# Kernel optimization log

Hardware: AMD Instinct MI355X
Metric: run time of the kernel (lower is better)

## Reference

```python
import numpy as np
import jax
import jax.numpy as jnp
from jax import lax

D_MODEL = 4096
BATCH = 1
SEQ = 16384
DEPTH = 2

GRID_W = 64
CTX_LEN = 256
EPS = 1e-6
ROPE_BASE = 10000.0
NEG = -1e30
BLOCK = 128

W_GROUP = D_MODEL // 4
D_MIX = 4 * W_GROUP

LRU_W = W_GROUP
LRU_BLOCKS = 8
LRU_BS = LRU_W // LRU_BLOCKS
LRU_CONV = 4
LRU_C = 8.0

SWA_HEADS = 8
SWA_KV_HEADS = 2
SWA_HD = W_GROUP // SWA_HEADS
SWA_WINDOW = 128

MLA_HEADS = 8
MLA_NOPE = 128
MLA_ROPE = 64
MLA_V = W_GROUP // MLA_HEADS
MLA_Q_RANK = 768
MLA_KV_RANK = 256

ML_HEADS = 8
ML_HD = W_GROUP // ML_HEADS
ML_CHUNK = 128

IN_SIZES = (LRU_W, LRU_W,
            SWA_HEADS * SWA_HD, SWA_KV_HEADS * SWA_HD, SWA_KV_HEADS * SWA_HD, W_GROUP,
            MLA_Q_RANK, MLA_KV_RANK, MLA_ROPE, W_GROUP,
            W_GROUP, W_GROUP, W_GROUP, W_GROUP, 4 * ML_HEADS, W_GROUP)
N_IN = sum(IN_SIZES)


def rms_norm(x, g):
    xf = x.astype(jnp.float32)
    y = xf * lax.rsqrt(jnp.mean(xf * xf, axis=-1, keepdims=True) + EPS)
    return (y * g.astype(jnp.float32)).astype(x.dtype)


def split_cols(p):
    return jnp.split(p, np.cumsum(IN_SIZES)[:-1].tolist(), axis=-1)


def grid_positions(n_tok):
    rows = n_tok // GRID_W
    row = jnp.repeat(jnp.arange(rows, dtype=jnp.int32), GRID_W)
    col = jnp.tile(jnp.arange(GRID_W, dtype=jnp.int32), rows)
    return row, col


def rope_1d(x, pos):
    half = x.shape[-1] // 2
    freqs = jnp.power(ROPE_BASE, -jnp.arange(half, dtype=jnp.float32) / half)
    ang = pos.astype(jnp.float32)[:, None] * freqs[None, :]
    cos, sin = jnp.cos(ang), jnp.sin(ang)
    xf = x.astype(jnp.float32)
    x1, x2 = xf[..., :half], xf[..., half:]
    return jnp.concatenate([x1 * cos - x2 * sin, x2 * cos + x1 * sin], axis=-1).astype(x.dtype)


def rope_2d(x, row, col):
    h = x.shape[-1] // 2
    return jnp.concatenate([rope_1d(x[..., :h], row), rope_1d(x[..., h:], col)], axis=-1)


def centred_conv(x, w, b):
    k_w = w.shape[0]
    left = k_w // 2
    right = k_w - 1 - left
    t = x.shape[1]
    xp = jnp.pad(x, ((0, 0), (left, right), (0, 0)))
    out = b
    for j in range(k_w):
        out = out + xp[:, j:j + t, :] * w[j]
    return out


def block_diag(u, w, b):
    bsz, t, _ = u.shape
    ub = u.reshape(bsz, t, LRU_BLOCKS, LRU_BS)
    y = jnp.einsum('btnk,nkj->btnj', ub, w.astype(jnp.float32)).reshape(bsz, t, LRU_W)
    return y + b.astype(jnp.float32)


def rglru_coeffs(u, lam, wa, ba, wx, bx):
    r = jax.nn.sigmoid(block_diag(u, wa, ba))
    i = jax.nn.sigmoid(block_diag(u, wx, bx))
    log_a = -LRU_C * r * jax.nn.softplus(-lam.astype(jnp.float32))
    a = jnp.exp(log_a)
    return a, jnp.sqrt(-jnp.expm1(2.0 * log_a)) * (i * u)


def linear_scan(a, b, h0, reverse):
    idx = -1 if reverse else 0
    b = b.at[:, idx].add(a[:, idx] * h0)

    def combine(left, right):
        a_l, b_l = left
        a_r, b_r = right
        return a_l * a_r, a_r * b_l + b_r

    return lax.associative_scan(combine, (a, b), reverse=reverse, axis=1)[1]


def rglru_mixer(u, uc, conv_w, conv_b, lam, wa, ba, wx, bx, need_ctx):
    u = centred_conv(u, conv_w, conv_b).astype(jnp.float32)
    uc = centred_conv(uc, conv_w, conv_b).astype(jnp.float32)
    zero = jnp.zeros((u.shape[0], LRU_W), jnp.float32)
    ys, ycs = [], []
    for d in range(2):
        rev = d == 1
        a_c, b_c = rglru_coeffs(uc, lam[d], wa[d], ba[d], wx[d], bx[d])
        h_c = linear_scan(a_c, b_c, zero, rev)
        h0 = h_c[:, 0] if rev else h_c[:, -1]
        a, b = rglru_coeffs(u, lam[d], wa[d], ba[d], wx[d], bx[d])
        ys.append(linear_scan(a, b, h0, rev))
        ycs.append(h_c)
    y = ys[0] + ys[1]
    yc = ycs[0] + ycs[1] if need_ctx else None
    return y, yc


def swa_mixer(q, k, v, qc, kc, vc, sink, row, col, need_ctx):
    bsz, s, _ = q.shape
    grp = SWA_HEADS // SWA_KV_HEADS
    nblk = s // BLOCK
    scale = SWA_HD ** -0.5

    def heads_q(t):
        return t.reshape(bsz, t.shape[1], SWA_KV_HEADS, grp, SWA_HD).transpose(0, 2, 3, 1, 4)

    def heads_kv(t):
        return t.reshape(bsz, t.shape[1], SWA_KV_HEADS, SWA_HD).transpose(0, 2, 1, 3)

    ql = rope_2d(heads_q(q), row, col)
    kl = rope_2d(heads_kv(k), row, col)
    vl = heads_kv(v)
    kcx, vcx = heads_kv(kc), heads_kv(vc)
    n_ctx = kcx.shape[2]
    sink_l = sink.reshape(SWA_KV_HEADS, grp).astype(jnp.float32)

    def band(t):
        tp = jnp.pad(t, ((0, 0), (0, 0), (BLOCK, BLOCK), (0, 0)))
        tb = tp.reshape(bsz, SWA_KV_HEADS, nblk + 2, BLOCK, SWA_HD)
        return jnp.concatenate([tb[:, :, :-2], tb[:, :, 1:-1], tb[:, :, 2:]], axis=3)

    kw, vw = band(kl), band(vl)
    qb = ql.reshape(bsz, SWA_KV_HEADS, grp, nblk, BLOCK, SWA_HD)
    qi = jnp.arange(nblk)[:, None] * BLOCK + jnp.arange(BLOCK)[None, :]
    kj = (jnp.arange(nblk)[:, None] - 1) * BLOCK + jnp.arange(3 * BLOCK)[None, :]
    valid = ((jnp.abs(qi[:, :, None] - kj[:, None, :]) <= SWA_WINDOW)
             & (kj[:, None, :] >= 0) & (kj[:, None, :] < s))
    s_loc = jnp.einsum('bkgnqd,bkntd->bkgnqt', qb, kw).astype(jnp.float32) * scale
    s_loc = jnp.where(valid, s_loc, NEG)
    s_ctx = jnp.einsum('bkgnqd,bkcd->bkgnqc', qb, kcx).astype(jnp.float32) * scale
    s_sink = jnp.broadcast_to(sink_l[None, :, :, None, None, None], s_ctx.shape[:-1] + (1,))
    p = jax.nn.softmax(jnp.concatenate([s_loc, s_ctx, s_sink], axis=-1), axis=-1).astype(vl.dtype)
    t3 = 3 * BLOCK
    o = (jnp.einsum('bkgnqt,bkntd->bkgnqd', p[..., :t3], vw)
         + jnp.einsum('bkgnqc,bkcd->bkgnqd', p[..., t3:t3 + n_ctx], vcx))
    y = o.reshape(bsz, SWA_KV_HEADS, grp, s, SWA_HD).transpose(0, 3, 1, 2, 4).reshape(bsz, s, SWA_HEADS * SWA_HD)
    yc = None
    if need_ctx:
        qcx = heads_q(qc)
        sc = jnp.einsum('bkgqd,bkcd->bkgqc', qcx, kcx).astype(jnp.float32) * scale
        sc_sink = jnp.broadcast_to(sink_l[None, :, :, None, None], sc.shape[:-1] + (1,))
        pc = jax.nn.softmax(jnp.concatenate([sc, sc_sink], axis=-1), axis=-1).astype(vcx.dtype)
        oc = jnp.einsum('bkgqc,bkcd->bkgqd', pc[..., :n_ctx], vcx)
        yc = oc.transpose(0, 3, 1, 2, 4).reshape(bsz, n_ctx, SWA_HEADS * SWA_HD)
    return y, yc


def mla_mixer(cq, ckv, kr, cqc, ckvc, krc, q_norm, w_uq, kv_norm, w_ukv, row, col, need_ctx):
    bsz, s, _ = cq.shape
    nh = MLA_HEADS
    scale = (MLA_NOPE + MLA_ROPE) ** -0.5

    def q_heads(c_):
        t = c_.shape[1]
        qf = (rms_norm(c_, q_norm) @ w_uq).reshape(bsz, t, nh, MLA_NOPE + MLA_ROPE).transpose(0, 2, 1, 3)
        return qf[..., :MLA_NOPE], qf[..., MLA_NOPE:]

    def kv_heads(c_):
        t = c_.shape[1]
        kv = (rms_norm(c_, kv_norm) @ w_ukv).reshape(bsz, t, nh, MLA_NOPE + MLA_V).transpose(0, 2, 1, 3)
        return kv[..., :MLA_NOPE], kv[..., MLA_NOPE:]

    qn, qr = q_heads(cq)
    qr = rope_2d(qr, row, col)
    kn, vl = kv_heads(ckv)
    krl = rope_2d(kr, row, col)
    knc, vcx = kv_heads(ckvc)
    k_nope = jnp.concatenate([kn, knc], axis=2)
    v_all = jnp.concatenate([vl, vcx], axis=2)
    k_rope = jnp.concatenate([krl, krc], axis=1)

    def attend(blk):
        qn_b, qr_b = blk
        sc = (jnp.einsum('bhqd,bhkd->bhqk', qn_b, k_nope)
              + jnp.einsum('bhqd,bkd->bhqk', qr_b, k_rope)).astype(jnp.float32) * scale
        p = jax.nn.softmax(sc, axis=-1).astype(v_all.dtype)
        return jnp.einsum('bhqk,bhkd->bhqd', p, v_all)

    nblk = s // BLOCK

    def to_blocks(t):
        return t.reshape(bsz, nh, nblk, BLOCK, t.shape[-1]).transpose(2, 0, 1, 3, 4)

    o = lax.map(attend, (to_blocks(qn), to_blocks(qr)))
    y = o.transpose(1, 0, 3, 2, 4).reshape(bsz, s, nh * MLA_V)
    yc = None
    if need_ctx:
        qnc, qrc = q_heads(cqc)
        sc = (jnp.einsum('bhqd,bhkd->bhqk', qnc, knc)
              + jnp.einsum('bhqd,bkd->bhqk', qrc, krc)).astype(jnp.float32) * scale
        pc = jax.nn.softmax(sc, axis=-1).astype(vcx.dtype)
        oc = jnp.einsum('bhqk,bhkd->bhqd', pc, vcx)
        yc = oc.transpose(0, 2, 1, 3).reshape(bsz, oc.shape[2], nh * MLA_V)
    return y, yc


def mlstm_chunked(q, k, v, ig, lf, state):
    c0, n0, m0 = state
    bsz, nh, t, d = q.shape
    nc = t // ML_CHUNK

    def chunks(z):
        return z.reshape((bsz, nh, nc, ML_CHUNK) + z.shape[3:])

    qc, kc, vc, igc, lfc = chunks(q), chunks(k), chunks(v), chunks(ig), chunks(lf)
    b = jnp.cumsum(lfc, axis=-1)
    g = b[..., -1]
    w_log = g[..., None] - b + igc
    m_loc = jnp.max(w_log, axis=-1)
    w = jnp.exp(w_log - m_loc[..., None])
    c_loc = jnp.einsum('bhnl,bhnld,bhnle->bhnde', w, kc, vc)
    n_loc = jnp.einsum('bhnl,bhnld->bhnd', w, kc)

    def step(carry, inp):
        c_, n_, m_ = carry
        g_, m_l, c_l, n_l = inp
        m_new = jnp.maximum(g_ + m_, m_l)
        a = jnp.exp(g_ + m_ - m_new)
        e = jnp.exp(m_l - m_new)
        new = (a[..., None, None] * c_ + e[..., None, None] * c_l,
# ... rest of the reference not shown
```

## Files before the change

### kernel.hip

```cpp
#include <hip/hip_runtime.h>
#include <cstdio>
#include <cstdint>
#include <cmath>

#define LAS __attribute__((address_space(3)))
typedef unsigned short bf16_t;
typedef short bf16x8 __attribute__((ext_vector_type(8)));
typedef short s16x4 __attribute__((ext_vector_type(4)));
typedef float f32x2 __attribute__((ext_vector_type(2)));
typedef float f32x4 __attribute__((ext_vector_type(4)));
typedef float f32x16 __attribute__((ext_vector_type(16)));
typedef unsigned u32x2 __attribute__((ext_vector_type(2)));
typedef unsigned u32x4 __attribute__((ext_vector_type(4)));
typedef unsigned int u32x4v __attribute__((__vector_size__(16)));

constexpr int DM = 4096, SEQ = 16384, CTX = 256, T = SEQ + CTX  , DEPTH = 2;
constexpr int NIN = 11872;
constexpr int PW = 11776;
constexpr int NPAD = 12032;
constexpr int NCH = T / 128;
constexpr int S_LRU_U = 0, S_LRU_G = 1024, S_SWA_Q = 2048, S_SWA_K = 3072, S_SWA_V = 3328, S_SWA_G = 3584, S_CQ = 4608, S_CKV = 5376,
              S_MLA_G = 5632, S_ML_Q = 6656, S_ML_K = 7680, S_ML_V = 8704, S_ML_O = 9728, S_ML_G = 10752, S_MISC = 11776;
constexpr int O_LRU_U = 0, O_LRU_G = 1024, O_SWA_Q = 2048, O_SWA_K = 3072, O_SWA_V = 3328, O_SWA_G = 3584, O_CQ = 4608, O_CKV = 5376, O_KR = 5632,
              O_MLA_G = 5696, O_ML_Q = 6720, O_ML_K = 7744, O_ML_V = 8768, O_ML_O = 9792, O_ML_GT = 10816, O_ML_G = 10848;
// ... 490 lines not shown
        __syncthreads(); \
        bf16_t* dp_ = (D).dp; const int itn_ = (ITN); \
        if (itn_ < NB_ALL) { (D) = big_item(F, itn_, q, kp); TLOAD(D, V0, V1); }       \
        _Pragma("unroll") for (int j = 0; j < 4; ++j) { const int kc = (c8 + 8 * j) * 4; \
            u32x4 w; w.x = tile[sr * 129 + kc]; w.y = tile[sr * 129 + kc + 1]; w.z = tile[sr * 129 + kc + 2]; w.w = tile[sr * 129 + kc + 3]; \
            *(u32x4*)(dp_ + (size_t)sr * DM + 2 * kc) = w; } \
        __syncthreads(); } while (0)
__device__ __forceinline__ void big_transposes(const Frame& F) {
    LAS unsigned* tile = (LAS unsigned*)(F.lds + LDS_RING);
    const int q = F.tid & 15, kp = F.tid >> 4, sr = F.tid >> 3, c8 = F.tid & 7;
    int it = F.bid; if (it >= NB_ALL) return;
    TDesc da = big_item(F, it, q, kp), db = da; f32x4 a0[4], a1[4], b0[4], b1[4];
    TLOAD(da, a0, a1);
    const bool hasb = it + F.G < NB_ALL;
    if (hasb) { db = big_item(F, it + F.G, q, kp); TLOAD(db, b0, b1); }
    for (; it < NB_ALL; it += 2 * F.G) {
        TSTEP(da, a0, a1, it + 2 * F.G);
        if (it + F.G < NB_ALL) TSTEP(db, b0, b1, it + 3 * F.G);
    }
}
#undef TLOAD
#undef TSTEP

__device__ __forceinline__ void p0_prologue(const Frame& F) {
    if (F.bid == 0) rope_tables(F);
    for (int it = F.bid; it < 768; it += F.G) mod_item(F, it);
    REP(14) big_transposes(F);
    constexpr int N_UQ = 24 * 3, N_UKV = 32, N_LRU = 32 * 4, N_L = N_UQ + N_UKV + N_LRU;
    for (int it = F.bid; it < 2 * N_L; it += F.G) {
        const int l = it / N_L; int r = it - l * N_L;
        if (r < N_UQ) { transpose_item<256>(F, F.w_uq + (size_t)l * 768 * 1536, 1536, 768, WSP(bf16_t, WS_WUQ) + (size_t)l * 1536 * 768, F.q_norm + l * 768, CmUq(), (r / 3) * 64, (r % 3) * 256); continue; }
        r -= N_UQ;
        if (r < N_UKV) { transpose_item<256>(F, F.w_ukv + (size_t)l * 256 * 2048, 2048, 256, WSP(bf16_t, WS_WUKV) + (size_t)l * 2048 * 256, F.kv_norm + l * 256, CmId(), r * 64, 0); continue; }
        r -= N_UKV;
        { const int mat = r >> 2, q = r & 3, gate = mat >> 4, db = mat & 15;
          const float* src = (gate ? F.wx : F.wa) + ((size_t)l * 16 + db) * 16384;
          bf16_t* dst = WSP(bf16_t, WS_LRUW) + (((size_t)l * 2 + (db >> 3)) * 2 + gate) * 8 * 16384 + (size_t)(db & 7) * 16384;
          transpose_item<64>(F, src, 128, 128, dst, nullptr, CmId(), (q >> 1) * 64, (q & 1) * 64); }
    }
}

__device__ __forceinline__ float wave_sum(float v) {
#pragma unroll
    for (int o = 32; o >= 1; o >>= 1) v += __shfl_xor(v, o);
    return v;
}
typedef unsigned int u32x2v __attribute__((__vector_size__(8)));
__device__ __forceinline__ __amdgpu_buffer_rsrc_t mk_rsrc(const void* p, size_t bytes) { return __builtin_amdgcn_make_buffer_rsrc((void*)p, (short)0, (int)bytes, 0x00020000); }
__device__ __forceinline__ f32x4 bld_f4(__amdgpu_buffer_rsrc_t r, unsigned vo, unsigned so) { const u32x4v v = __builtin_amdgcn_raw_buffer_load_b128(r, (int)vo, (int)so, 0); return __builtin_bit_cast(f32x4, v); }
__device__ __forceinline__ u32x2 bld_u2(__amdgpu_buffer_rsrc_t r, unsigned vo, unsigned so) { const u32x2v v = __builtin_amdgcn_raw_buffer_load_b64(r, (int)vo, (int)so, 0); return __builtin_bit_cast(u32x2, v); }
__device__ __forceinline__ void bst_f4(__amdgpu_buffer_rsrc_t r, unsigned vo, unsigned so, f32x4 x) { __builtin_amdgcn_raw_buffer_store_b128(__builtin_bit_cast(u32x4v, x), r, (int)vo, (int)so, 0); }
__device__ __forceinline__ void bst_u2(__amdgpu_buffer_rsrc_t r, unsigned vo, unsigned so, u32x2 x) { __builtin_amdgcn_raw_buffer_store_b64(__builtin_bit_cast(u32x2v, x), r, (int)vo, (int)so, 0); }
__device__ __forceinline__ void norm_phase(const Frame& F, int l, int row_lo, int row_hi, int blk0, int nblk) {
    if (F.bid < blk0 || F.bid >= blk0 + nblk) return;
    const float* MOD = WSP(float, WS_MOD);
    const __amdgpu_buffer_rsrc_t rZ = mk_rsrc(WSP(bf16_t, WS_Z), (size_t)T * DM * 2), rH = mk_rsrc(WSP(bf16_t, WS_H), (size_t)T * DM * 2);
    const __amdgpu_buffer_rsrc_t rXC = mk_rsrc(WSP(float, WS_XC), (size_t)CTX * DM * 4), rOut = mk_rsrc(F.out, (size_t)SEQ * DM * 4);
    const __amdgpu_buffer_rsrc_t rX = mk_rsrc(F.x, (size_t)SEQ * DM * 4), rCtx = mk_rsrc(F.ctx, (size_t)CTX * DM * 4);
    const unsigned vo = (unsigned)F.lane * 16u, vo2 = (unsigned)F.lane * 8u;
    LAS float* tab = (LAS float*)(F.lds + LDS_RING);
    { const int v_lo = (l == 0) ? 0 : (row_lo < CTX ? 1 : 0), v_hi = (l == 0) ? 1 : v_lo;
      for (int v = v_lo; v <= v_hi; ++v)
#pragma unroll
          for (int k = 0; k < 2; ++k) { const int c = (F.tid + NTHR * k) * 4;
              if (l < 2) { const f32x4 gp = *(const f32x4*)(F.g_pre + l * DM + c), sc = *(const f32x4*)(MOD + (size_t)(l * 2 + v) * 12288 + DM + c), sh = *(const f32x4*)(MOD + (size_t)(l * 2 + v) * 12288 + c);
                  *(LAS f32x4*)(tab + (v * 3 + 0) * DM + c) = gp * (sc + 1.f); *(LAS f32x4*)(tab + (v * 3 + 1) * DM + c) = sh; }
              if (l >= 1) { const f32x4 gt = *(const f32x4*)(MOD + (size_t)((l - 1) * 2 + v) * 12288 + 2 * DM + c), gq = *(const f32x4*)(F.g_post + (l - 1) * DM + c);
                  *(LAS f32x4*)(tab + (v * 3 + 2) * DM + c) = gt * gq; } } }
    __syncthreads();
    for (int row = row_lo + (F.bid - blk0) * NWAVE + F.wave; row < row_hi; row += nblk * NWAVE) {
        const bool is_ctx = row < CTX;
        const unsigned rr = (unsigned)(is_ctx ? row : row - CTX) * (unsigned)(DM * 4);
        const LAS float* tv = tab + (is_ctx ? 3 : 0) * DM + F.lane * 4;
        f32x4 xv[16];
        if (l <= 1) {
#pragma unroll
            for (int i = 0; i < 16; ++i) xv[i] = is_ctx ? bld_f4(rCtx, vo, rr + i * 1024u) : bld_f4(rX, vo, rr + i * 1024u);
        } else {
#pragma unroll
            for (int i = 0; i < 16; ++i) { if (is_ctx) xv[i] = bld_f4(rXC, vo, rr + i * 1024u);
                else { const u32x2 t = bld_u2(rOut, vo2, rr + i * 512u); xv[i] = (f32x4){bflo(t.x), bfhi(t.x), bflo(t.y), bfhi(t.y)}; } }
        }
        if (l >= 1) {
            const float rstd_z = rsqrtf(wave_sum(WSP(float, WS_ST2)[(size_t)row * 64 + F.lane]) * (1.f / DM) + EPS);
            const unsigned zo = (unsigned)row * (unsigned)(DM * 2);
#pragma unroll
            for (int i = 0; i < 16; ++i) {
                const u32x2 zz = bld_u2(rZ, vo2, zo + i * 512u); const f32x4 g4 = *(const LAS f32x4*)(tv + 2 * DM + i * 256);
                xv[i][0] += g4[0] * (bflo(zz.x) * rstd_z); xv[i][1] += g4[1] * (bfhi(zz.x) * rstd_z);
                xv[i][2] += g4[2] * (bflo(zz.y) * rstd_z); xv[i][3] += g4[3] * (bfhi(zz.y) * rstd_z);
                if (is_ctx) bst_f4(rXC, vo, rr + i * 1024u, xv[i]);
                else if (l == 1) { u32x2 w; w.x = cvt_pk_bf16(xv[i][0], xv[i][1]); w.y = cvt_pk_bf16(xv[i][2], xv[i][3]); bst_u2(rOut, vo2, rr + i * 512u, w); }
                else bst_f4(rOut, vo, rr + i * 1024u, xv[i]); }
        }
        if (l < 2) {
            float ss = 0.f;
#pragma unroll
            for (int i = 0; i < 16; ++i) ss += dot4(xv[i]);
            const float rstd = rsqrtf(wave_sum(ss) * (1.f / DM) + EPS);
            const unsigned ho = (unsigned)row * (unsigned)(DM * 2);
#pragma unroll
            for (int i = 0; i < 16; ++i) {
                const f32x4 a4 = *(const LAS f32x4*)(tv + i * 256), b4 = *(const LAS f32x4*)(tv + DM + i * 256);
                const float h0 = xv[i][0] * rstd * a4[0] + b4[0], h1 = xv[i][1] * rstd * a4[1] + b4[1];
                const float h2 = xv[i][2] * rstd * a4[2] + b4[2], h3 = xv[i][3] * rstd * a4[3] + b4[3];
                u32x2 w; w.x = cvt_pk_bf16(h0, h1); w.y = cvt_pk_bf16(h2, h3); bst_u2(rH, vo2, ho + i * 512u, w); }
        }
    }
    __syncthreads();
}

#define SBAR() __builtin_amdgcn_sched_barrier(0)
__device__ __forceinline__ int crow(int r, int hi) { return (r & 3) + 8 * (r >> 2) + 4 * hi; }
__device__ __forceinline__ int v_st(int k, int c) { const int kk = (k & ~0xC) | ((k & 4) << 1) | ((k & 8) >> 1); return ((kk >> 3) * 4 + (c >> 5)) * 512 + ((kk & 7) * 32 + (c & 31)) * 2; }
__device__ __forceinline__ int v_rd_base(int lane) { return ((lane & 3) << 3) | (((lane >> 2) & 3) << 6) | (((lane >> 4) & 1) << 5) | (((lane >> 5) & 1) << 8); }
constexpr int v_rd_off(int d0, int ks, int half) { return d0 * 512 + ks * 4096 + half * 2048; }
template <int OFF> __device__ __forceinline__ s16x4 tr_read(int vb) {
    s16x4 r; asm volatile("ds_read_b64_tr_b16 %0, %1 offset:%2" : "=&v"(r) : "v"(vb), "i"(OFF) : "memory"); return r;
}
template <int S> __device__ __forceinline__ void pv_rd(int vb, s16x4& a, s16x4& b, s16x4& c, s16x4& d) {
    a = tr_read<v_rd_off(S >> 1, 2 * (S & 1), 0)>(vb); b = tr_read<v_rd_off(S >> 1, 2 * (S & 1), 1)>(vb);
    c = tr_read<v_rd_off(S >> 1, 2 * (S & 1) + 1, 0)>(vb); d = tr_read<v_rd_off(S >> 1, 2 * (S & 1) + 1, 1)>(vb);
}
#define PVPK(L, H) (bf16x8){L[0], L[1], L[2], L[3], H[0], H[1], H[2], H[3]}
#define PV_STEP(S, OD, PA, PB, CA, CB, CC, CD, NA, NB, NC, ND_) do { if (S < 7) pv_rd<(S < 7 ? S + 1 : 7)>(vb, NA, NB, NC, ND_); \
    if (S < 7) asm volatile("s_waitcnt lgkmcnt(4)" : "+v"(CA), "+v"(CB), "+v"(CC), "+v"(CD) :: "memory"); else asm volatile("s_waitcnt lgkmcnt(0)" : "+v"(CA), "+v"(CB), "+v"(CC), "+v"(CD) :: "memory"); \
    OD = __builtin_amdgcn_mfma_f32_32x32x16_bf16(PVPK(CA, CB), PA, OD, 0, 0, 0); OD = __builtin_amdgcn_mfma_f32_32x32x16_bf16(PVPK(CC, CD), PB, OD, 0, 0, 0); } while (0)
__device__ __forceinline__ void pv_d0(f32x16* o, int vb, bf16x8 pa0, bf16x8 pa1, bf16x8 pa2, bf16x8 pa3) {
    s16x4 a0, b0, c0, d0, a1, b1, c1, d1;
    pv_rd<0>(vb, a0, b0, c0, d0);
    PV_STEP(0, o[0], pa0, pa1, a0, b0, c0, d0, a1, b1, c1, d1);
    PV_STEP(1, o[0], pa2, pa3, a1, b1, c1, d1, a0, b0, c0, d0);
    PV_STEP(2, o[1], pa0, pa1, a0, b0, c0, d0, a1, b1, c1, d1);
    PV_STEP(3, o[1], pa2, pa3, a1, b1, c1, d1, a0, b0, c0, d0);
    PV_STEP(4, o[2], pa0, pa1, a0, b0, c0, d0, a1, b1, c1, d1);
    PV_STEP(5, o[2], pa2, pa3, a1, b1, c1, d1, a0, b0, c0, d0);
    PV_STEP(6, o[3], pa0, pa1, a0, b0, c0, d0, a1, b1, c1, d1);
    PV_STEP(7, o[3], pa2, pa3, a1, b1, c1, d1, a0, b0, c0, d0);
}
#undef PV_STEP
#undef PVPK
constexpr float THR2 = 11.5415603f;
template <int ABL = 0>
__device__ __forceinline__ void partialSM(f32x16& p0, f32x16& p1, float& m_reg, float& alpha) {
    if (ABL == 1) { alpha = 1.f; return; }
    float pmax = p0[0];
// ... 242 lines not shown
    LAS float* vec = (LAS float*)(WK1 + 128 * TLD);
    const bf16_t* P = WSP(bf16_t, WS_P); const float* G = WSP(float, WS_G);
    const size_t r0 = (size_t)n * 128;
    load_tile128(Kt, P + r0 * PW + S_ML_K + hd * 128, PW, tid); load_tile128(Vt, P + r0 * PW + S_ML_V + hd * 128, PW, tid);
    if (tid < 128) { const float* g = G + (r0 + tid) * 32; vec[tid] = log_sigmoidf_(g[8 + hd]); vec[128 + tid] = g[hd]; vec[256 + tid] = log_sigmoidf_(g[24 + hd]); vec[384 + tid] = g[16 + hd]; }
    __syncthreads();
    if (wave < 2) { const int dir = wave; const MlStats s = ml_cum(vec + dir * 256, vec + dir * 256 + 128, dir, lane);
        const float umax = wave_max(fmaxf(s.u0, s.u1));
        const int t0 = dir == 0 ? 2 * lane : 127 - 2 * lane, t1 = dir == 0 ? 2 * lane + 1 : 126 - 2 * lane;
        vec[512 + dir * 128 + t0] = __expf(s.u0 - umax); vec[512 + dir * 128 + t1] = __expf(s.u1 - umax);
        const float gtot = __shfl(s.cum1, 63);
        if (lane == 0) { float* gm = WSP(float, WS_GM) + ((size_t)n * 16 + dir * 8 + hd) * 2; gm[0] = gtot; gm[1] = gtot + umax; } }
    __syncthreads();
#pragma unroll
    for (int i = 0; i < 4; ++i) { const int idx = tid + NTHR * i, r = idx >> 4, oc = idx & 15; const u32x4 kv = *(const LAS u32x4*)(Kt + r * TLD + oc * 8);
        const float k0 = bflo(kv.x), k1 = bfhi(kv.x), k2 = bflo(kv.y), k3 = bfhi(kv.y), k4 = bflo(kv.z), k5 = bfhi(kv.z), k6 = bflo(kv.w), k7 = bfhi(kv.w);
#pragma unroll
        for (int dir = 0; dir < 2; ++dir) { const float w = vec[512 + dir * 128 + r]; u32x4 o; o.x = cvt_pk_bf16(w * k0, w * k1); o.y = cvt_pk_bf16(w * k2, w * k3); o.z = cvt_pk_bf16(w * k4, w * k5); o.w = cvt_pk_bf16(w * k6, w * k7);
            *(LAS u32x4*)((dir ? WK1 : WK0) + r * TLD + oc * 8) = o; } }
    { const int dir = tid >> 8, d = tid & 127, half = (tid >> 7) & 1; float s_ = 0.f;
#pragma unroll 8
        for (int q = 0; q < 64; ++q) s_ += vec[512 + dir * 128 + half * 64 + q] * bf2f(Kt[(half * 64 + q) * TLD + d]);
        vec[768 + tid] = s_; }
    __syncthreads();
    if (tid < 256) { const int dir = tid >> 7, d = tid & 127; WSP(float, WS_NLOC)[((size_t)n * 16 + dir * 8 + hd) * 128 + d] = vec[768 + dir * 256 + d] + vec[768 + dir * 256 + 128 + d]; }
    const int wr = wave >> 2, wc = wave & 3, li = lane & 15, lq = lane >> 4;
#pragma unroll 1
    for (int dir = 0; dir < 2; ++dir) {
        const LAS bf16_t* WK = dir ? WK1 : WK0;
        f32x4 acc[4][2];
#pragma unroll
        for (int m = 0; m < 4; ++m)
#pragma unroll
            for (int nn = 0; nn < 2; ++nn) acc[m][nn] = (f32x4){0.f, 0.f, 0.f, 0.f};
        TrFrag tk[2][4], tv[2][2];
#define CL_ISSUE(ks, st) do { _Pragma("unroll") for (int m = 0; m < 4; ++m) frag_tr_issue(tk[st][m], WK, TLD, 64 * wr + 16 * m, 32 * (ks), lane); \
            _Pragma("unroll") for (int nn = 0; nn < 2; ++nn) frag_tr_issue_p(tv[st][nn], Vt, TLD, 32 * wc, nn, 32 * (ks), lane); } while (0)
#define CL_MMA(st) do { SBAR(); _Pragma("unroll") for (int m = 0; m < 4; ++m) _Pragma("unroll") for (int nn = 0; nn < 2; ++nn) \
            acc[m][nn] = __builtin_amdgcn_mfma_f32_16x16x32_bf16(TRGET(tv[st][nn]), TRGET(tk[st][m]), acc[m][nn], 0, 0, 0); SBAR(); } while (0)
        CL_ISSUE(0, 0);
        CL_ISSUE(1, 1); LDS_WAIT(12); CL_MMA(0);
        CL_ISSUE(2, 0); LDS_WAIT(12); CL_MMA(1);
        CL_ISSUE(3, 1); LDS_WAIT(12); CL_MMA(0);
        LDS_WAIT(0); CL_MMA(1);
#undef CL_ISSUE
#undef CL_MMA
        bf16_t* CL = WSP(bf16_t, WS_CLOC) + ((size_t)n * 16 + dir * 8 + hd) * 16384;
#pragma unroll
        for (int m = 0; m < 4; ++m) *(u32x4*)(CL + (64 * wr + 16 * m + li) * 128 + 32 * wc + 8 * lq) = pack8(acc[m][0], acc[m][1]);
    }
    __syncthreads();
}

__device__ __forceinline__ void ml_scan(const Frame& F, int gid) {
    const int chain = gid >> 11, q = gid & 2047, dir = chain >> 3;
    const bf16_t* CL = WSP(bf16_t, WS_CLOC); const float* NL = WSP(float, WS_NLOC); const float* GM = WSP(float, WS_GM);
    bf16_t* CI = WSP(bf16_t, WS_CIN); float* NI = WSP(float, WS_NIN); float* MI = WSP(float, WS_MIN);
    f32x4 C0 = {0.f, 0.f, 0.f, 0.f}, C1 = {0.f, 0.f, 0.f, 0.f}, nv = {0.f, 0.f, 0.f, 0.f}; float m = 0.f;
#pragma unroll 13
    for (int s = 0; s < NCH; ++s) {
        const int n = chunk_at(dir, s); const size_t cc = (size_t)n * 16 + chain;
        const u32x4 cl = *(const u32x4*)(CL + cc * 16384 + q * 8);
        const float g = GM[cc * 2], ml = GM[cc * 2 + 1];
        *(u32x4*)(CI + cc * 16384 + q * 8) = pack8(C0, C1);
        if (q == 0) MI[cc] = m;
        const float mnew = fmaxf(g + m, ml), a = __expf(g + m - mnew), e = __expf(ml - mnew);
        if (q < 32) { *(f32x4*)(NI + cc * 128 + q * 4) = nv; const f32x4 nl = *(const f32x4*)(NL + cc * 128 + q * 4); nv = nv * a + nl * e; }
        const f32x4 l0 = {bflo(cl.x), bfhi(cl.x), bflo(cl.y), bfhi(cl.y)}, l1 = {bflo(cl.z), bfhi(cl.z), bflo(cl.w), bfhi(cl.w)};
        C0 = C0 * a + l0 * e; C1 = C1 * a + l1 * e; m = mnew;
    }
}

struct MlPre { bf16x8 q[4], k[4], v[4], c[4]; float g[4], nin, min_; };
__device__ __forceinline__ void ml_pre_issue(MlPre& R, const Frame& F, int item, int tid, int wave, bool live = true) {
    const int hd = item & 7, n = item >> 3;
    const bf16_t* P = WSP(bf16_t, WS_P);
    const __amdgpu_buffer_rsrc_t rp = mk_rsrc(P + (size_t)n * 128 * PW + hd * 128, live ? (size_t)128 * PW * 2 : 0), rc = mk_rsrc(WSP(bf16_t, WS_CIN) + ((size_t)n * 16 + hd) * 16384, live ? 32768 : 0);
    const unsigned vp = (unsigned)((tid >> 4) * PW + (tid & 15) * 8) * 2u;
#pragma unroll
    for (int i = 0; i < 4; ++i) { R.q[i] = buf_ld16(rp, vp, (unsigned)(i * 32 * PW + S_ML_Q) * 2u); R.k[i] = buf_ld16(rp, vp, (unsigned)(i * 32 * PW + S_ML_K) * 2u);
        R.v[i] = buf_ld16(rp, vp, (unsigned)(i * 32 * PW + S_ML_V) * 2u); R.c[i] = buf_ld16(rc, (unsigned)tid * 16u, (unsigned)i * 8192u); }
    if (tid < 128) { const float* g = WSP(float, WS_G) + ((size_t)n * 128 + tid) * 32; R.g[0] = g[8 + hd]; R.g[1] = g[hd]; R.g[2] = g[24 + hd]; R.g[3] = g[16 + hd]; }
    if (tid < 256) R.nin = WSP(float, WS_NIN)[((size_t)n * 16 + (tid >> 7) * 8 + hd) * 128 + (tid & 127)];
    if (wave < 2) R.min_ = WSP(float, WS_MIN)[(size_t)n * 16 + wave * 8 + hd];
}
__device__ __forceinline__ void ml_pre_commit(const MlPre& R, LAS bf16_t* Qt, LAS float* vec, int tid) {
    LAS bf16_t* KP = Qt + 128 * TLD; LAS bf16_t* Vt = KP + 128 * TLD; LAS bf16_t* Ct = Vt + 128 * TLD;
#pragma unroll
    for (int i = 0; i < 4; ++i) { const int idx = tid + NTHR * i, o = (idx >> 4) * TLD + (idx & 15) * 8;
        *(LAS bf16x8*)(Qt + o) = R.q[i]; *(LAS bf16x8*)(KP + o) = R.k[i]; *(LAS bf16x8*)(Vt + o) = R.v[i]; *(LAS bf16x8*)(Ct + o) = R.c[i]; }
    if (tid < 128) { vec[tid] = log_sigmoidf_(R.g[0]); vec[128 + tid] = R.g[1]; vec[256 + tid] = log_sigmoidf_(R.g[2]); vec[384 + tid] = R.g[3]; }
    if (tid < 256) vec[2688 + tid] = R.nin;
}
__device__ __forceinline__ void ml_out_loop(const Frame& F, int l, int it0) {
  if (it0 >= NCH * 8) return;
  LAS bf16_t* Qt = (LAS bf16_t*)(F.lds + LDS_RING); LAS bf16_t* KP = Qt + 128 * TLD; LAS bf16_t* Vt = KP + 128 * TLD; LAS bf16_t* Ct = Vt + 128 * TLD;
  LAS float* vec = (LAS float*)(Ct + 128 * TLD);
  float m_cur;
  { MlPre R0; ml_pre_issue(R0, F, it0, F.tid, F.wave); ml_pre_commit(R0, Qt, vec, F.tid); m_cur = R0.min_; }
  __syncthreads();
#pragma unroll 1
  for (int item = it0; item < NCH * 8; item += F.G) {
    int tz_ = F.tid; asm volatile("" : "+v"(tz_));
    const int hd = item & 7, n = item >> 3; const int tid = tz_, lane = tz_ & 63, wave = F.wave;
    const bf16_t* P = WSP(bf16_t, WS_P);
    const size_t r0 = (size_t)n * 128;
    bf16x8 c1r[4];
    if (wave < 2) { const int dir = wave; const MlStats s = ml_cum(vec + dir * 256, vec + dir * 256 + 128, dir, lane);
        const float m_in = m_cur;
        const float inc = wave_scan_max(fmaxf(s.u0, s.u1), lane); float pre = __shfl_up(inc, 1); if (lane == 0) pre = -3.0e38f;
        const float M0 = fmaxf(pre, s.u0), M1 = inc;
        const float mu0 = fmaxf(m_in, M0), mu1 = fmaxf(m_in, M1);
        const int t0 = dir == 0 ? 2 * lane : 127 - 2 * lane, t1 = dir == 0 ? 2 * lane + 1 : 126 - 2 * lane;
        LAS float* v = vec + 512 + dir * 512;
        v[t0] = s.u0; v[t1] = s.u1; v[128 + t0] = mu0; v[128 + t1] = mu1; v[256 + t0] = __expf(m_in - mu0); v[256 + t1] = __expf(m_in - mu1);
        v[384 + t0] = __expf(-(s.cum0 + mu0)); v[384 + t1] = __expf(-(s.cum1 + mu1)); }
    const int wr = wave >> 2, wc = wave & 3, li = lane & 15, lq = lane >> 4;
    f32x4 sacc[4][2];
#pragma unroll
    for (int m = 0; m < 4; ++m)
#pragma unroll
        for (int nn = 0; nn < 2; ++nn) sacc[m][nn] = (f32x4){0.f, 0.f, 0.f, 0.f};
// ... 242 lines not shown
}

#ifndef PHMASK
#define PHMASK 0xFFFF
#endif
#define EN(b) ((PHMASK >> (b)) & 1)
#define IN(k) ph_in(lds, (k))
#define SEAM(k) do { if (IN(k) && IN((k) + 1)) grid_barrier(lds); } while (0)

template <int l>
__device__ __forceinline__ void layer_phases(LAS unsigned char* lds, const int wave0) {
        const int pb = 1 + 7 * l;
        const bool need_ctx = (l == 0);
        if (EN(1) && IN(pb + 0)) REP(1) {
            const Frame F = load_frame(lds, wave0);
            if (l == 0) norm_phase(F, 0, 0, T, 0, F.G);
            else {
                if (F.bid < 16) {
                    pg8::Gemm g{WSP(bf16_t, WS_Y), WSP(bf16_t, WS_WOUT) + (size_t)(l - 1) * DM * DM, CTX, DM, DM, DM, DM};
                    pg8::StaticOrder S; S.init(CTX, DM, 16, F.bid);
                    EpiOut E{WSP(bf16_t, WS_Z), WSP(float, WS_ST2), 0};
                    pg8::gemm_phase<EpiOut>(F.lds + LDS_RING, g, S, E, F.tid);
                }
                { const Frame F2 = load_frame(lds, wave0); norm_phase(F2, l, CTX, T, 16, F2.G - 16); }
            }
        }
        if (l > 0) SEAM(pb + 0);
        if (l > 0 && EN(1) && IN(pb + 1)) { const Frame F = load_frame(lds, wave0); norm_phase(F, l, 0, CTX, 0, F.G); }
        SEAM(pb + 1);
        if (EN(2) && IN(pb + 2)) REP(2) {
            const Frame F = load_frame(lds, wave0);
            pg8::Gemm g{WSP(bf16_t, WS_H), WSP(bf16_t, WS_WIN) + (size_t)l * NPAD * DM, T, NPAD, DM, DM, DM};
            pg8::StaticOrder S; S.init(T, NPAD, F.G, F.bid);
            EpiIn E{WSP(bf16_t, WS_P), WSP(bf16_t, WS_KV), WSP(float, WS_G), WSP(float, WS_ST1), WSP(float, WS_TAB16), WSP(float, WS_TAB32), F.gate_b + l * 32};
            pg8::gemm_phase<EpiIn>(F.lds + LDS_RING, g, S, E, F.tid);
        }
        SEAM(pb + 2);
        if (IN(pb + 3)) {
            if (EN(3)) REP(3) { const Frame F = load_frame(lds, wave0); pg8::Gemm g{WSP(bf16_t, WS_P) + S_CQ, WSP(bf16_t, WS_WUQ) + (size_t)l * 1536 * 768, T, 1536, 768, PW, 768};
              pg8::StaticOrder S; S.init(T, 1536, F.G, F.bid);
              EpiUq E{WSP(bf16_t, WS_QM), WSP(float, WS_ST1), WSP(float, WS_TAB16)};
              pg8::gemm_phase<EpiUq>(F.lds + LDS_RING, g, S, E, F.tid); }
            if (EN(4)) REP(4) { const Frame F = load_frame(lds, wave0); pg8::Gemm g{WSP(bf16_t, WS_P) + S_CKV, WSP(bf16_t, WS_WUKV) + (size_t)l * 2048 * 256, T, 2048, 256, PW, 256};
              pg8::StaticOrder S; S.init(T, 2048, F.G, (F.bid + F.G - 136) % F.G);
              EpiUkv E{WSP(bf16_t, WS_KV), WSP(float, WS_ST1)};
              pg8::gemm_phase<EpiUkv>(F.lds + LDS_RING, g, S, E, F.tid); }
            const int nswa = 512 + (need_ctx ? 8 : 0);
            if (EN(5)) REP(5) { const Frame F = load_frame(lds, wave0); for (int u = (F.bid + F.G - 144) % F.G; u < nswa; u += F.G) swa_unit(F, l, u); }
            if (EN(6)) REP(6) { const Frame F = load_frame(lds, wave0); for (int it = (F.bid + F.G - 152) % F.G; it < NCH * 8; it += F.G) ml_cloc_item(F, it); }
            if (EN(7)) REP(7) { const Frame F = load_frame(lds, wave0); for (int it = (F.bid + F.G - 168) % F.G; it < NCH * 16; it += F.G) lru_item(F, l, it); }
        }
        SEAM(pb + 3);
        if (IN(pb + 4)) {
            if (EN(8)) REP(8) { const Frame F = load_frame(lds, wave0); if (F.tid < 128) ml_scan(F, F.bid * 128 + F.tid);
            else if (F.tid >= 256 && F.bid < 8) lru_carry(F, F.bid * 256 + (F.tid - 256)); }
            const int nmla = 512 + (need_ctx ? 8 : 0);
            if (EN(9)) { const Frame F = load_frame(lds, wave0); for (int u = F.bid; u < nmla; u += F.G) mla_unit<0>(F, u); }
            if (EN(9) && ((REPMASK >> 9) & 1)) { const Frame F = load_frame(lds, wave0); for (int u = F.bid; u < nmla; u += F.G) mla_unit<ABL_KIND>(F, u); }
        }
        SEAM(pb + 4);
        if (IN(pb + 5)) {
            const int n0 = need_ctx ? 0 : 2;
            if (EN(10)) REP(10) { const Frame F = load_frame(lds, wave0); lru_out(F, n0 * 128, need_ctx ? 16 : 0); }
            if (EN(11)) REP(11) { const Frame F = load_frame(lds, wave0); ml_out_loop(F, l, n0 * 8 + F.bid); }
        }
        SEAM(pb + 5);
        if (EN(12) && IN(pb + 6)) REP(12) {
            const Frame F = load_frame(lds, wave0);
            pg8::Gemm g{WSP(bf16_t, WS_Y) + (size_t)CTX * DM, WSP(bf16_t, WS_WOUT) + (size_t)l * DM * DM, SEQ, DM, DM, DM, DM};
            pg8::StaticOrder S; S.init(SEQ, DM, F.G, F.bid);
            EpiOut E{WSP(bf16_t, WS_Z), WSP(float, WS_ST2), CTX};
            pg8::gemm_phase<EpiOut>(F.lds + LDS_RING, g, S, E, F.tid);
        }
        SEAM(pb + 6);
}

constexpr int N_PHASES = 16;
__global__ void __launch_bounds__(NTHR, 2) hybrid_fwd(Args args) {
    extern __shared__ __attribute__((aligned(16))) unsigned char lds_raw[];
    LAS unsigned char* const lds = (LAS unsigned char*)lds_raw;
    const int wave0 = __builtin_amdgcn_readfirstlane((int)threadIdx.x >> 6);
    if (threadIdx.x < 16) ((LAS unsigned*)(lds + LDS_MISC))[threadIdx.x] = 0u;
    if (threadIdx.x < 26) { const unsigned long long p = threadIdx.x < 24 ? (unsigned long long)args.in[threadIdx.x] : (threadIdx.x == 24 ? (unsigned long long)args.out : (unsigned long long)args.ws);
        ((LAS unsigned*)(lds + LDS_PTRS))[2 * threadIdx.x] = (unsigned)p; ((LAS unsigned*)(lds + LDS_PTRS))[2 * threadIdx.x + 1] = (unsigned)(p >> 32); }
    if (threadIdx.x == 0) { ((LAS int*)(lds + LDS_MISC))[8] = args.ph_lo; ((LAS int*)(lds + LDS_MISC))[9] = args.ph_hi; }
    __syncthreads();
    const int lo = args.ph_lo, hi = args.ph_hi;
    if (hi - lo > 1) (void)xcd_barrier_post((unsigned*)(args.ws + WS_CTL), (volatile LAS unsigned*)(lds + LDS_MISC));

    if (EN(0) && IN(0)) REP(0) { const Frame F = load_frame(lds, wave0); p0_prologue(F); }
    SEAM(0);
    layer_phases<0>(lds, wave0);
    layer_phases<1>(lds, wave0);
    if (EN(13) && IN(15)) { const Frame F = load_frame(lds, wave0); norm_phase(F, 2, CTX, T, 0, F.G); }
#undef IN
#undef SEAM
}

#ifndef N_LAUNCHES
#define N_LAUNCHES 1
#endif
extern "C" void kernel_launch(void* const* d_in, const int* in_sizes, int n_in, void* d_out, int out_size, void* d_ws, size_t ws_size, hipStream_t stream) {
    static int grid = 0;
    if (grid == 0) {
        if (n_in != 24 || in_sizes[0] != SEQ * DM || out_size != SEQ * DM || ws_size < WS_END) {
            fprintf(stderr, "kernel_launch: unexpected shapes (n_in %d, in0 %d, out %d, ws %zu, need %zu); nothing launched\n", n_in, n_in > 0 ? in_sizes[0] : -1, out_size, ws_size, (size_t)WS_END); grid = -1; return; }
        int dev = 0, cus = 0;
        if (hipGetDevice(&dev) != hipSuccess || hipDeviceGetAttribute(&cus, hipDeviceAttributeMultiprocessorCount, dev) != hipSuccess) { grid = -1; return; }
// ... 20 lines not shown
```

Measured before the change: 8.037 ms.

## Software-pipeline mLSTM chunk-state scan and keep intermediate residual in fp32

The mLSTM cross-chunk scan now stages per-chunk gate and stabiliser values in LDS and double-buffers batches of 13 chunk-state loads, so global load latency overlaps the serial recurrence. The normaliser scan moves into its own small routine on separate threads. The layer-1 latent residual is now stored and reloaded as fp32 instead of bf16, which removes a rounding step but doubles that traffic. Blocks that have no rows in the norm phase also return early. These changes target latency in the serial scan phase.

```diff
diff --git a/kernel.hip b/kernel.hip
--- a/kernel.hip
+++ b/kernel.hip
@@ -566,7 +566,7 @@
 __device__ __forceinline__ void bst_f4(__amdgpu_buffer_rsrc_t r, unsigned vo, unsigned so, f32x4 x) { __builtin_amdgcn_raw_buffer_store_b128(__builtin_bit_cast(u32x4v, x), r, (int)vo, (int)so, 0); }
 __device__ __forceinline__ void bst_u2(__amdgpu_buffer_rsrc_t r, unsigned vo, unsigned so, u32x2 x) { __builtin_amdgcn_raw_buffer_store_b64(__builtin_bit_cast(u32x2v, x), r, (int)vo, (int)so, 0); }
 __device__ __forceinline__ void norm_phase(const Frame& F, int l, int row_lo, int row_hi, int blk0, int nblk) {
-    if (F.bid < blk0 || F.bid >= blk0 + nblk) return;
+    if (F.bid < blk0 || F.bid >= blk0 + nblk || row_lo + (F.bid - blk0) * NWAVE >= row_hi) return;
     const float* MOD = WSP(float, WS_MOD);
     const __amdgpu_buffer_rsrc_t rZ = mk_rsrc(WSP(bf16_t, WS_Z), (size_t)T * DM * 2), rH = mk_rsrc(WSP(bf16_t, WS_H), (size_t)T * DM * 2);
     const __amdgpu_buffer_rsrc_t rXC = mk_rsrc(WSP(float, WS_XC), (size_t)CTX * DM * 4), rOut = mk_rsrc(F.out, (size_t)SEQ * DM * 4);
@@ -592,8 +592,7 @@
             for (int i = 0; i < 16; ++i) xv[i] = is_ctx ? bld_f4(rCtx, vo, rr + i * 1024u) : bld_f4(rX, vo, rr + i * 1024u);
         } else {
 #pragma unroll
-            for (int i = 0; i < 16; ++i) { if (is_ctx) xv[i] = bld_f4(rXC, vo, rr + i * 1024u);
-                else { const u32x2 t = bld_u2(rOut, vo2, rr + i * 512u); xv[i] = (f32x4){bflo(t.x), bfhi(t.x), bflo(t.y), bfhi(t.y)}; } }
+            for (int i = 0; i < 16; ++i) xv[i] = is_ctx ? bld_f4(rXC, vo, rr + i * 1024u) : bld_f4(rOut, vo, rr + i * 1024u);
         }
         if (l >= 1) {
             const float rstd_z = rsqrtf(wave_sum(WSP(float, WS_ST2)[(size_t)row * 64 + F.lane]) * (1.f / DM) + EPS);
@@ -603,9 +602,7 @@
                 const u32x2 zz = bld_u2(rZ, vo2, zo + i * 512u); const f32x4 g4 = *(const LAS f32x4*)(tv + 2 * DM + i * 256);
                 xv[i][0] += g4[0] * (bflo(zz.x) * rstd_z); xv[i][1] += g4[1] * (bfhi(zz.x) * rstd_z);
                 xv[i][2] += g4[2] * (bflo(zz.y) * rstd_z); xv[i][3] += g4[3] * (bfhi(zz.y) * rstd_z);
-                if (is_ctx) bst_f4(rXC, vo, rr + i * 1024u, xv[i]);
-                else if (l == 1) { u32x2 w; w.x = cvt_pk_bf16(xv[i][0], xv[i][1]); w.y = cvt_pk_bf16(xv[i][2], xv[i][3]); bst_u2(rOut, vo2, rr + i * 512u, w); }
-                else bst_f4(rOut, vo, rr + i * 1024u, xv[i]); }
+                if (is_ctx) bst_f4(rXC, vo, rr + i * 1024u, xv[i]); else bst_f4(rOut, vo, rr + i * 1024u, xv[i]); }
         }
         if (l < 2) {
             float ss = 0.f;
@@ -954,22 +951,39 @@
     __syncthreads();
 }
 
-__device__ __forceinline__ void ml_scan(const Frame& F, int gid) {
-    const int chain = gid >> 11, q = gid & 2047, dir = chain >> 3;
-    const bf16_t* CL = WSP(bf16_t, WS_CLOC); const float* NL = WSP(float, WS_NLOC); const float* GM = WSP(float, WS_GM);
-    bf16_t* CI = WSP(bf16_t, WS_CIN); float* NI = WSP(float, WS_NIN); float* MI = WSP(float, WS_MIN);
-    f32x4 C0 = {0.f, 0.f, 0.f, 0.f}, C1 = {0.f, 0.f, 0.f, 0.f}, nv = {0.f, 0.f, 0.f, 0.f}; float m = 0.f;
-#pragma unroll 13
-    for (int s = 0; s < NCH; ++s) {
-        const int n = chunk_at(dir, s); const size_t cc = (size_t)n * 16 + chain;
-        const u32x4 cl = *(const u32x4*)(CL + cc * 16384 + q * 8);
-        const float g = GM[cc * 2], ml = GM[cc * 2 + 1];
-        *(u32x4*)(CI + cc * 16384 + q * 8) = pack8(C0, C1);
-        if (q == 0) MI[cc] = m;
-        const float mnew = fmaxf(g + m, ml), a = __expf(g + m - mnew), e = __expf(ml - mnew);
-        if (q < 32) { *(f32x4*)(NI + cc * 128 + q * 4) = nv; const f32x4 nl = *(const f32x4*)(NL + cc * 128 + q * 4); nv = nv * a + nl * e; }
-        const f32x4 l0 = {bflo(cl.x), bfhi(cl.x), bflo(cl.y), bfhi(cl.y)}, l1 = {bflo(cl.z), bfhi(cl.z), bflo(cl.w), bfhi(cl.w)};
-        C0 = C0 * a + l0 * e; C1 = C1 * a + l1 * e; m = mnew;
+constexpr int SCB = 13;
+__device__ __forceinline__ void ml_scan(const Frame& F, int chain, int q, const LAS float* sg, const LAS float* sml) {
+    const int dir = chain >> 3;
+    const bf16_t* CL = WSP(bf16_t, WS_CLOC) + (size_t)chain * 16384 + q * 8; bf16_t* CI = WSP(bf16_t, WS_CIN) + (size_t)chain * 16384 + q * 8; float* MI = WSP(float, WS_MIN) + chain;
+    f32x4 C0 = {0.f, 0.f, 0.f, 0.f}, C1 = {0.f, 0.f, 0.f, 0.f}; float m = 0.f;
+    u32x4 ca[SCB], cb[SCB];
+#define SC_LOAD(buf, s0) do { _Pragma("unroll") for (int j = 0; j < SCB; ++j) { const int n = chunk_at(dir, (s0) + j); buf[j] = *(const u32x4*)(CL + (size_t)n * (16 * 16384)); } } while (0)
+#define SC_STEP(buf, s0) do { _Pragma("unroll") for (int j = 0; j < SCB; ++j) { const int s = (s0) + j, n = chunk_at(dir, s); const float g = sg[s], ml = sml[s]; \
+        *(u32x4*)(CI + (size_t)n * (16 * 16384)) = pack8(C0, C1); if (q == 0) MI[n * 16] = m; \
+        const float mnew = fmaxf(g + m, ml), a = __expf(g + m - mnew), e = __expf(ml - mnew); const u32x4 cl = buf[j]; \
+        const f32x4 l0 = {bflo(cl.x), bfhi(cl.x), bflo(cl.y), bfhi(cl.y)}, l1 = {bflo(cl.z), bfhi(cl.z), bflo(cl.w), bfhi(cl.w)}; \
+        C0 = C0 * a + l0 * e; C1 = C1 * a + l1 * e; m = mnew; } } while (0)
+    SC_LOAD(ca, 0);
+#pragma unroll 1
+    for (int s0 = 0; s0 < NCH - 2 * SCB; s0 += 2 * SCB) { SC_LOAD(cb, s0 + SCB); SC_STEP(ca, s0); SC_LOAD(ca, s0 + 2 * SCB); SC_STEP(cb, s0 + SCB); }
+    SC_LOAD(cb, NCH - SCB); SC_STEP(ca, NCH - 2 * SCB); SC_STEP(cb, NCH - SCB);
+#undef SC_LOAD
+#undef SC_STEP
+}
+__device__ __forceinline__ void ml_nscan(const Frame& F, int chain, int q4, const LAS float* sg, const LAS float* sml) {
+    const int dir = chain >> 3;
+    const float* NL = WSP(float, WS_NLOC) + (size_t)chain * 128 + q4 * 4; float* NI = WSP(float, WS_NIN) + (size_t)chain * 128 + q4 * 4;
+    f32x4 nv = {0.f, 0.f, 0.f, 0.f}; float m = 0.f;
+#pragma unroll 1
+    for (int s0 = 0; s0 < NCH; s0 += SCB) {
+        f32x4 nl[SCB];
+#pragma unroll
+        for (int j = 0; j < SCB; ++j) { const int n = chunk_at(dir, s0 + j); nl[j] = *(const f32x4*)(NL + (size_t)n * 2048); }
+#pragma unroll
+        for (int j = 0; j < SCB; ++j) { const int s = s0 + j, n = chunk_at(dir, s); const float g = sg[s], ml = sml[s];
+            *(f32x4*)(NI + (size_t)n * 2048) = nv;
+            const float mnew = fmaxf(g + m, ml), a = __expf(g + m - mnew), e = __expf(ml - mnew);
+            nv = nv * a + nl[j] * e; m = mnew; }
     }
 }
 
@@ -1318,8 +1332,15 @@
         }
         SEAM(pb + 3);
         if (IN(pb + 4)) {
-            if (EN(8)) REP(8) { const Frame F = load_frame(lds, wave0); if (F.tid < 128) ml_scan(F, F.bid * 128 + F.tid);
-            else if (F.tid >= 256 && F.bid < 8) lru_carry(F, F.bid * 256 + (F.tid - 256)); }
+            if (EN(8)) REP(8) { const Frame F = load_frame(lds, wave0);
+                LAS float* sg = (LAS float*)(F.lds + LDS_RING); LAS float* sml = sg + 192;
+                const int chain = F.bid >> 4;
+                if (F.tid < NCH) { const int n = chunk_at(chain >> 3, F.tid); const float* gm = WSP(float, WS_GM) + ((size_t)n * 16 + chain) * 2; sg[F.tid] = gm[0]; sml[F.tid] = gm[1]; }
+                __syncthreads();
+                if (F.tid < 128) ml_scan(F, chain, (F.bid & 15) * 128 + F.tid, sg, sml);
+                else if (F.tid < 160 && (F.bid & 15) == 0) ml_nscan(F, chain, F.tid - 128, sg, sml);
+                else if (F.tid >= 256 && F.bid < 8) lru_carry(F, F.bid * 256 + (F.tid - 256));
+                __syncthreads(); }
             const int nmla = 512 + (need_ctx ? 8 : 0);
             if (EN(9)) { const Frame F = load_frame(lds, wave0); for (int u = F.bid; u < nmla; u += F.G) mla_unit<0>(F, u); }
             if (EN(9) && ((REPMASK >> 9) & 1)) { const Frame F = load_frame(lds, wave0); for (int u = F.bid; u < nmla; u += F.G) mla_unit<ABL_KIND>(F, u); }
```

New measurement: 7.976 ms. About the same (-0.8%).
